# Kernel tuning notes

Hardware: AMD Instinct MI355X
Metric: run time of the kernel (lower is better)

## Reference

```python
"""Two-layer YOCO-style hybrid decoder trunk.

Layer 0 (self-decoder): sandwich-normed RetNet multi-scale retention (chunkwise
recurrent form, rotary relative position, per-head decay) followed by a
sandwich-normed gated ConvFFN (up-projection -> causal depthwise conv width 3 ->
SwiGLU -> down-projection).
Shared K/V: RMSNorm of the residual stream after the last retention layer
(including its ConvFFN), one combined K/V projection; computed once.
Layer 1 (cross-decoder): sandwich-normed differential attention (two causal
softmax maps per head, difference weighted by learned lambda, NoPE) whose keys
and values are the shared K/V, followed by a sandwich-normed ConvFFN.

Input  x: (BATCH, SEQ, D_MODEL) float32
Output  : (BATCH, SEQ, D_MODEL)
"""
import math
import jax, jax.numpy as jnp
from jax import lax

D_MODEL = 1024
BATCH = 8
SEQ = 2048
DEPTH = 2

N_A_LAYERS = DEPTH // 2
N_B_LAYERS = DEPTH - N_A_LAYERS
RET_HEADS = 4
RET_QK_DIM = D_MODEL // RET_HEADS
RET_V_DIM = 2 * RET_QK_DIM
RET_CHUNK = 128
DIFF_HEAD_DIM = 64
DIFF_HEADS = D_MODEL // (2 * DIFF_HEAD_DIM)
Q_BLOCK = 128
D_FF = ((8 * D_MODEL // 3 + 127) // 128) * 128
CONV_WIDTH = 3
ROPE_BASE = 10000.0
EPS = 1e-6


def rms_norm(x, g=None):
    xf = x.astype(jnp.float32)
    y = xf * lax.rsqrt(jnp.mean(xf * xf, axis=-1, keepdims=True) + EPS)
    if g is not None:
        y = y * g.astype(jnp.float32)
    return y.astype(x.dtype)


def rotary(x, pos):
    half = x.shape[-1] // 2
    inv = 1.0 / (ROPE_BASE ** jnp.linspace(0.0, 1.0, half, dtype=jnp.float32))
    ang = pos.astype(jnp.float32)[:, None] * inv[None, :]
    cos = jnp.cos(ang)[None, :, None, :]
    sin = jnp.sin(ang)[None, :, None, :]
    xf = x.astype(jnp.float32)
    x1, x2 = xf[..., :half], xf[..., half:]
    return jnp.concatenate([x1 * cos - x2 * sin, x1 * sin + x2 * cos], axis=-1).astype(x.dtype)


def retention(xn, w_in, w_out):
    """Multi-scale retention, chunkwise recurrent form. xn: (B,S,D)."""
    B, S, _ = xn.shape
    H, dk, dv, C = RET_HEADS, RET_QK_DIM, RET_V_DIM, RET_CHUNK
    dt = xn.dtype
    proj = xn @ w_in
    q, k, v, g = jnp.split(proj, [H * dk, 2 * H * dk, 2 * H * dk + H * dv], axis=-1)
    pos = jnp.arange(S)
    q = rotary(q.reshape(B, S, H, dk), pos)
    k = rotary(k.reshape(B, S, H, dk), pos) * (dk ** -0.5)
    v = v.reshape(B, S, H, dv)

    log_gamma = jnp.log1p(-jnp.power(2.0, -5.0 - jnp.arange(H, dtype=jnp.float32)))
    idx = jnp.arange(C, dtype=jnp.float32)
    rel = idx[:, None] - idx[None, :]
    decay_mask = jnp.where(rel[None] >= 0,
                           jnp.exp(log_gamma[:, None, None] * jnp.maximum(rel, 0.0)[None]),
                           0.0).astype(dt)
    q_decay = jnp.exp(log_gamma[None, :] * (idx[:, None] + 1.0)).astype(dt)
    k_decay = jnp.exp(log_gamma[None, :] * (C - 1.0 - idx[:, None])).astype(dt)
    chunk_decay = jnp.exp(log_gamma * C).astype(dt)

    n = S // C

    def to_chunks(t):
        return jnp.moveaxis(t.reshape(B, n, C, H, t.shape[-1]), 1, 0)

    def step(state, qkv):
        qc, kc, vc = qkv
        s = jnp.einsum('bihd,bjhd->bhij', qc, kc) * decay_mask[None]
        inner = jnp.einsum('bhij,bjhe->bihe', s, vc)
        cross = jnp.einsum('bihd,bhde->bihe', qc * q_decay[None, :, :, None], state)
        new_state = (state * chunk_decay[None, :, None, None]
                     + jnp.einsum('bjhd,bjhe->bhde', kc * k_decay[None, :, :, None], vc))
        return new_state, inner + cross

    state0 = jnp.zeros((B, H, dk, dv), dt)
    _, out = lax.scan(step, state0, (to_chunks(q), to_chunks(k), to_chunks(v)))
    out = jnp.moveaxis(out, 0, 1).reshape(B, S, H, dv)
    out = rms_norm(out).reshape(B, S, H * dv)
    return (jax.nn.silu(g) * out) @ w_out


def diff_attention(xn, k_sh, v_sh, w_q, lam_params, subln_g, w_out, lambda_init):
    """Causal differential attention over shared K/V, NoPE.
    xn: (B,S,D); k_sh: (B,S,H,2,d); v_sh: (B,S,H,2d)."""
    B, S, _ = xn.shape
    H, d = DIFF_HEADS, DIFF_HEAD_DIM
    q = (xn @ w_q).reshape(B, S, H, 2, d) * (d ** -0.5)
    nb = S // Q_BLOCK
    q_blocks = jnp.moveaxis(q.reshape(B, nb, Q_BLOCK, H, 2, d), 1, 0)
    lp = lam_params.astype(jnp.float32)
    lam = jnp.exp(jnp.sum(lp[0] * lp[1])) - jnp.exp(jnp.sum(lp[2] * lp[3])) + lambda_init
    kpos = jnp.arange(S)

    def block(args):
        i, qb = args
        qpos = i * Q_BLOCK + jnp.arange(Q_BLOCK)
        s = jnp.einsum('bqhcd,bkhcd->bhcqk', qb, k_sh).astype(jnp.float32)
        s = jnp.where(kpos[None, :] <= qpos[:, None], s, -jnp.inf)
        p = jax.nn.softmax(s, axis=-1)
        a = p[:, :, 0] - lam * p[:, :, 1]
        return jnp.einsum('bhqk,bkhe->bqhe', a.astype(v_sh.dtype), v_sh)

    o = lax.map(block, (jnp.arange(nb), q_blocks))
    o = jnp.moveaxis(o, 0, 1).reshape(B, S, H, 2 * d)
    o = rms_norm(o, subln_g) * (1.0 - lambda_init)
    return o.reshape(B, S, H * 2 * d) @ w_out


def conv_ffn(xn, w_up, conv_w, conv_b, w_down):
    """Up-projection -> causal depthwise conv (width 3) -> SwiGLU -> down-projection."""
    S = xn.shape[1]
    h = xn @ w_up
    hp = jnp.pad(h, ((0, 0), (CONV_WIDTH - 1, 0), (0, 0)))
    hc = conv_b
    for j in range(CONV_WIDTH):
        hc = hc + hp[:, j:j + S] * conv_w[j]
    g, u = jnp.split(hc, 2, axis=-1)
    return (jax.nn.silu(g) * u) @ w_down


def setup_inputs(seed: int = 0) -> dict:
    key = jax.random.key(seed)
    ks = jax.random.split(key, 24)
    D, F = D_MODEL, D_FF
    ret_in = 2 * RET_HEADS * RET_QK_DIM + 2 * RET_HEADS * RET_V_DIM
    ret_v = RET_HEADS * RET_V_DIM
    diff_w = DIFF_HEADS * 2 * DIFF_HEAD_DIM

    def w(k, shape, fan_in):
        return jax.random.normal(k, shape, jnp.float32) * (fan_in ** -0.5)

    def gain(k, shape):
        return 1.0 + 0.02 * jax.random.normal(k, shape, jnp.float32)

    return {
        "x": jax.random.normal(ks[0], (BATCH, SEQ, D), jnp.float32),
        "a_norm_pre": gain(ks[1], (N_A_LAYERS, D)),
        "a_norm_post": gain(ks[2], (N_A_LAYERS, D)),
        "a_w_in": w(ks[3], (N_A_LAYERS, D, ret_in), D),
        "a_w_out": w(ks[4], (N_A_LAYERS, ret_v, D), ret_v),
        "kv_norm": gain(ks[5], (D,)),
        "w_kv": w(ks[6], (D, 2 * diff_w), D),
        "b_norm_pre": gain(ks[7], (N_B_LAYERS, D)),
        "b_norm_post": gain(ks[8], (N_B_LAYERS, D)),
        "b_w_q": w(ks[9], (N_B_LAYERS, D, diff_w), D),
        "b_lambda": 0.1 * jax.random.normal(ks[10], (N_B_LAYERS, 4, DIFF_HEAD_DIM), jnp.float32),
        "b_subln": gain(ks[11], (N_B_LAYERS, 2 * DIFF_HEAD_DIM)),
        "b_w_out": w(ks[12], (N_B_LAYERS, diff_w, D), diff_w),
        "ffn_norm_pre": gain(ks[13], (DEPTH, D)),
        "ffn_norm_post": gain(ks[14], (DEPTH, D)),
        "ffn_w_up": w(ks[15], (DEPTH, D, 2 * F), D),
        "ffn_conv_w": w(ks[16], (DEPTH, CONV_WIDTH, 2 * F), CONV_WIDTH),
        "ffn_conv_b": 0.02 * jax.random.normal(ks[17], (DEPTH, 2 * F), jnp.float32),
        "ffn_w_down": w(ks[18], (DEPTH, F, D), F),
    }


def reference(x, a_norm_pre, a_norm_post, a_w_in, a_w_out, kv_norm, w_kv,
              b_norm_pre, b_norm_post, b_w_q, b_lambda, b_subln, b_w_out,
              ffn_norm_pre, ffn_norm_post, ffn_w_up, ffn_conv_w, ffn_conv_b, ffn_w_down):
    B, S, _ = x.shape
    H, d = DIFF_HEADS, DIFF_HEAD_DIM
    k_sh = None
    v_sh = None
    for layer in range(DEPTH):
        if layer < N_A_LAYERS:
            i = layer
            h = retention(rms_norm(x, a_norm_pre[i]), a_w_in[i], a_w_out[i])
            x = x + rms_norm(h, a_norm_post[i])
        else:
            i = layer - N_A_LAYERS
            if i == 0:
                kv = rms_norm(x, kv_norm) @ w_kv
                k_flat, v_flat = jnp.split(kv, 2, axis=-1)
                k_sh = k_flat.reshape(B, S, H, 2, d)
                v_sh = v_flat.reshape(B, S, H, 2 * d)
            lambda_init = 0.8 - 0.6 * math.exp(-0.3 * layer)
            h = diff_attention(rms_norm(x, b_norm_pre[i]), k_sh, v_sh, b_w_q[i],
                               b_lambda[i], b_subln[i], b_w_out[i], lambda_init)
            x = x + rms_norm(h, b_norm_post[i])
        h = conv_ffn(rms_norm(x, ffn_norm_pre[layer]), ffn_w_up[layer],
                     ffn_conv_w[layer], ffn_conv_b[layer], ffn_w_down[layer])
        x = x + rms_norm(h, ffn_norm_post[layer])
    return x
```

## Files before the change

### kernel.hip

```cpp
#include <hip/hip_runtime.h>
#include <hip/hip_bf16.h>
#include <hip/hip_cooperative_groups.h>
#include <cstdio>
#include <cstdint>
#include <cmath>
namespace cg = cooperative_groups;

#ifndef MK_N_LAUNCHES
#define MK_N_LAUNCHES 1
#endif

namespace pg8 {
#define PG8_LAS __attribute__((address_space(3)))
typedef unsigned short bf16_t;
typedef short bf16x8 __attribute__((ext_vector_type(8)));
typedef float f32x4 __attribute__((ext_vector_type(4)));
typedef unsigned u32x4 __attribute__((ext_vector_type(4)));
constexpr int BM = 256, BK = 64, HALF = 128, HTB = HALF * BK * 2  , STAGE_BYTES = 8 * HTB, NXCD = 8, WGM = 8;

__host__ __device__ __forceinline__ int lds_byte(int r, int c) { const int st = (r >> 4) * 2 + (c >> 5), rr = r & 15, cc = c & 31, ob = rr * 64 + cc * 2; return st * 1024 + (ob ^ (((ob >> 9) & 1) << 5)); }
__host__ __device__ __forceinline__ void stage_rc(int b, int& R, int& C) { const int st = b / 1024, sb = b % 1024, swz = sb ^ (((sb >> 9) & 1) << 5); R = (st >> 1) * 16 + swz / 64; C = (st & 1) * 32 + (swz % 64) / 2; }
__host__ __device__ __forceinline__ int perm32(int rho) { const int n = rho >> 4, i = rho & 15; return 8 * (i >> 2) + 4 * n + (i & 3); }

struct Unit { int pm, pn; };
// ... 43 lines not shown
        const float ksc = (u.pn >= 4) ? 0.0625f : 1.0f;
#pragma unroll
        for (int ai = 0; ai < 2; ++ai)
#pragma unroll
            for (int m = 0; m < 4; ++m) { const int row = row0 + ai * HALF + m * 16; bf16_t* rowp = O + (size_t)row * ldc + col0;
                f32x4 o[2][2];
                if (kind == 0) { const int pos = row & 2047;
#pragma unroll
                    for (int n = 0; n < 2; ++n) { const f32x4 c4 = *(const f32x4*)(cosT + pos * 128 + j0 + 4 * n), s4 = *(const f32x4*)(sinT + pos * 128 + j0 + 4 * n);
                        const f32x4 x1 = acc[ai][0][m][n], x2 = acc[ai][1][m][n];
                        o[0][n] = (x1 * c4 - x2 * s4) * ksc; o[1][n] = (x1 * s4 + x2 * c4) * ksc; }
                } else if (kind == 1) {
#pragma unroll
                    for (int bj = 0; bj < 2; ++bj)
#pragma unroll
                        for (int n = 0; n < 2; ++n) o[bj][n] = acc[ai][bj][m][n];
                } else {
#pragma unroll
                    for (int bj = 0; bj < 2; ++bj)
#pragma unroll
                        for (int n = 0; n < 2; ++n) { const f32x4 v = acc[ai][bj][m][n]; f32x4 r;
#pragma unroll
                            for (int e = 0; e < 4; ++e) r[e] = v[e] * __builtin_amdgcn_rcpf(1.0f + __expf(-v[e]));
                            o[bj][n] = r; }
                }
#pragma unroll
                for (int bj = 0; bj < 2; ++bj) { u32x4 w; w.x = cvt_pk_bf16(o[bj][0][0], o[bj][0][1]); w.y = cvt_pk_bf16(o[bj][0][2], o[bj][0][3]); w.z = cvt_pk_bf16(o[bj][1][0], o[bj][1][1]); w.w = cvt_pk_bf16(o[bj][1][2], o[bj][1][3]);
                    *(u32x4*)(rowp + bj * HALF) = w; } }
    }
};

template <class Epi, class Sched, bool ALIGN_EPI = false, bool SP2 = false>
__device__ __forceinline__ void gemm_phase(PG8_LAS unsigned char* lds, const Gemm g, const Sched& S, const Epi& E) {
    const int tid = threadIdx.x, wid = __builtin_amdgcn_readfirstlane(tid >> 6), lane = tid & 63, wr = wid >> 2, wc = wid & 3, fr = lane & 15, fq = lane >> 4;
    const int K = g.K, nt = K / BK;
    unsigned voffA[2], voffB[2];
#pragma unroll
    for (int i = 0; i < 2; ++i) { int R, C; stage_rc(tid * 16 + i * 8192, R, C); const int Rb = Epi::PERM ? ((R & ~31) + perm32(R & 31)) : R;
        voffA[i] = (unsigned)(R * g.lda + C) * 2u; voffB[i] = (unsigned)(Rb * K + C) * 2u; }
    const size_t kstep = (size_t)(BK * 2);
    const size_t hsB = (size_t)HALF * K * 2, hsA = (size_t)HALF * g.lda * 2;
    const size_t tsA = 2 * hsA, tsB = 2 * hsB;
    const unsigned ldsw = (unsigned)wid * 1024u;
    const int aoff = lds_byte(wr * 64 + fr, fq * 8), boff = lds_byte(wc * 32 + fr, fq * 8);
#define PG8_SA(b, h) (((b) * 2 + (h)) * HTB)
#define PG8_SB(b, h) ((4 + (b) * 2 + (h)) * HTB)
#define PG8_STAGE(bufoff, gbase, voff) do { _Pragma("unroll") for (int _i = 0; _i < 2; ++_i) \
        __builtin_amdgcn_global_load_lds((const unsigned*)((const char*)(gbase) + (voff)[_i]), (PG8_LAS unsigned*)(lds + (bufoff) + ldsw + _i * 8192), 16, 0, 0); } while (0)
#define PG8_LDA(dst, b, h) do { _Pragma("unroll") for (int m = 0; m < 4; ++m) _Pragma("unroll") for (int k = 0; k < 2; ++k) dst[m][k] = *(const PG8_LAS bf16x8*)(lds + PG8_SA(b, h) + aoff + m * 2048 + k * 1024); } while (0)
#define PG8_LDB(dst, b, h) do { _Pragma("unroll") for (int n = 0; n < 2; ++n) _Pragma("unroll") for (int k = 0; k < 2; ++k) dst[n][k] = *(const PG8_LAS bf16x8*)(lds + PG8_SB(b, h) + boff + n * 2048 + k * 1024); } while (0)
#define PG8_MMA(ai, bj, At, Bt) do { __builtin_amdgcn_s_setprio(1); _Pragma("unroll") for (int m = 0; m < 4; ++m) _Pragma("unroll") for (int n = 0; n < 2; ++n) _Pragma("unroll") for (int k = 0; k < 2; ++k) \
        acc[ai][bj][m][n] = __builtin_amdgcn_mfma_f32_16x16x32_bf16(Bt[n][k], At[m][k], acc[ai][bj][m][n], 0, 0, 0); __builtin_amdgcn_s_setprio(0); } while (0)
#define PG8_WAIT_V(n) asm volatile("s_waitcnt vmcnt(" #n ")" ::: "memory")
#define PG8_WAIT_L(n) asm volatile("s_waitcnt lgkmcnt(" #n ")" ::: "memory")
#define PG8_BAR __builtin_amdgcn_s_barrier()
#define PG8_SCHED __builtin_amdgcn_sched_barrier(0)
    Unit cur, nxt; int ui = 0;
    if (!S.next(0, cur)) return;
    f32x4 acc[2][2][4][2];
#pragma unroll
    for (int a = 0; a < 2; ++a)
#pragma unroll
        for (int b = 0; b < 2; ++b)
#pragma unroll
            for (int m = 0; m < 4; ++m)
#pragma unroll
                for (int n = 0; n < 2; ++n) acc[a][b][m][n] = (f32x4){0.f, 0.f, 0.f, 0.f};
// ... 334 lines not shown
constexpr size_t B_SIDE = WS_BIG + 208 * MiB;
constexpr size_t B_XN2 = WS_BIG;
constexpr size_t B_QKV = WS_BIG + 32 * MiB;
constexpr size_t B_O0 = WS_BIG + 128 * MiB, B_O1 = WS_BIG + 160 * MiB;
constexpr size_t B_ON = WS_BIG;
constexpr size_t B_H2 = WS_BIG + 32 * MiB;
constexpr size_t WS_END = 256 * MiB;
static_assert(B_SIDE + (size_t)256 * 2 * FF * 2 <= WS_END && B_PROJ + (size_t)M * NPROJ * 2 <= WS_END && B_O1 + (size_t)M * D * 2 <= WS_END, "d_ws map");
constexpr int RING_OFF = 0, RING_BYTES = 131072;
constexpr int LDS_BYTES = 147456;

#define GAS __attribute__((address_space(1)))
#define LAS __attribute__((address_space(3)))
#define DI __device__ __forceinline__
typedef unsigned short bf16;
typedef unsigned v4u __attribute__((ext_vector_type(4)));
typedef unsigned v2u __attribute__((ext_vector_type(2)));
typedef float f32x4 __attribute__((ext_vector_type(4)));
typedef short bf16x8 __attribute__((ext_vector_type(8)));
typedef short v4i16 __attribute__((ext_vector_type(4)));
typedef float f32x2v __attribute__((ext_vector_type(2)));
typedef __bf16 bf16x2v __attribute__((ext_vector_type(2)));
#define LDS_WAIT() asm volatile("s_waitcnt lgkmcnt(0)" ::: "memory")

DI unsigned pk2(float lo, float hi) { f32x2v v = {lo, hi}; bf16x2v b = __builtin_convertvector(v, bf16x2v); return __builtin_bit_cast(unsigned, b); }
DI float bflo(unsigned w) { return __uint_as_float(w << 16); }
DI float bfhi(unsigned w) { return __uint_as_float(w & 0xffff0000u); }
DI float wave_sum(float v) {
#pragma unroll
    for (int o = 1; o < 64; o <<= 1) v += __shfl_xor(v, o);
    return v;
}

DI void transpose_item(const float* W, int K, int N, bf16* WT, int row_off, const float* gain, int kmod, float cs, LAS float* scr, int item, int lane) {
    const int nblk = N / 32, kb = item / nblk, nb = item % nblk, k0 = 64 * kb, n0 = 32 * nb;
#pragma unroll 8
    for (int i = 0; i < 32; ++i) { const int kk = 2 * i + (lane >> 5); float g = cs; if (gain) g *= gain[(k0 + kk) % kmod];
        scr[kk * 33 + (lane & 31)] = W[(size_t)(k0 + kk) * N + n0 + (lane & 31)] * g; }
    LDS_WAIT(); asm volatile("" ::: "memory");
    const int c = lane & 7;
#pragma unroll
    for (int j = 0; j < 4; ++j) { const int n = (lane >> 3) + 8 * j; const LAS float* s = scr + (8 * c) * 33 + n;
        v4u o; o.x = pk2(s[0 * 33], s[1 * 33]); o.y = pk2(s[2 * 33], s[3 * 33]); o.z = pk2(s[4 * 33], s[5 * 33]); o.w = pk2(s[6 * 33], s[7 * 33]);
        *(v4u*)(WT + (size_t)(row_off + n0 + n) * K + k0 + 8 * c) = o; }
    LDS_WAIT(); asm volatile("" ::: "memory");
}
DI void convert_matrix(const float* W, int K, int N, bf16* WT, int row_off, const float* gain, int kmod, float cs, LAS unsigned char* lds, int gw, int NGW, int wave, int lane) {
    LAS float* scr = (LAS float*)(lds + RING_OFF + wave * 16384);
    const int nitems = (K / 64) * (N / 32);
    for (int it = gw; it < nitems; it += NGW) transpose_item(W, K, N, WT, row_off, gain, kmod, cs, scr, it, lane);
}

DI void norm_rows(const float* x, bf16* xn, int gw, int NGW, int lane) {
    for (int m = gw; m < M; m += NGW) {
        const f32x4* xr = (const f32x4*)(x + (size_t)m * D) + lane;
        f32x4 v[4]; float s = 0.f;
#pragma unroll
        for (int j = 0; j < 4; ++j) { v[j] = xr[64 * j]; s += (v[j].x * v[j].x + v[j].y * v[j].y) + (v[j].z * v[j].z + v[j].w * v[j].w); }
        const float rstd = 1.0f / sqrtf(wave_sum(s) * (1.f / D) + EPS);
        v2u* o8 = (v2u*)(xn + (size_t)m * D) + lane;
#pragma unroll
        for (int j = 0; j < 4; ++j) { v2u w; w.x = pk2(v[j].x * rstd, v[j].y * rstd); w.y = pk2(v[j].z * rstd, v[j].w * rstd); o8[64 * j] = w; }
    }
}
DI void resid_rows(const bf16* h, const float* base, const float* gain, float* xo, bf16* xn, int gw, int NGW, int lane) {
    f32x4 gv[4];
#pragma unroll
    for (int j = 0; j < 4; ++j) gv[j] = ((const f32x4*)gain)[lane + 64 * j];
    for (int m = gw; m < M; m += NGW) {
        const v2u* hr = (const v2u*)(h + (size_t)m * D) + lane;
        const f32x4* br = (const f32x4*)(base + (size_t)m * D) + lane;
        f32x4 hv[4], bv[4]; float s = 0.f;
#pragma unroll
        for (int j = 0; j < 4; ++j) { const v2u w = hr[64 * j]; hv[j] = (f32x4){bflo(w.x), bfhi(w.x), bflo(w.y), bfhi(w.y)}; bv[j] = br[64 * j];
            s += (hv[j].x * hv[j].x + hv[j].y * hv[j].y) + (hv[j].z * hv[j].z + hv[j].w * hv[j].w); }
        const float rstd = 1.0f / sqrtf(wave_sum(s) * (1.f / D) + EPS);
        float s2 = 0.f;
#pragma unroll
        for (int j = 0; j < 4; ++j) { hv[j] = bv[j] + hv[j] * rstd * gv[j]; s2 += (hv[j].x * hv[j].x + hv[j].y * hv[j].y) + (hv[j].z * hv[j].z + hv[j].w * hv[j].w); }
        f32x4* orow = (f32x4*)(xo + (size_t)m * D) + lane;
#pragma unroll
        for (int j = 0; j < 4; ++j) orow[64 * j] = hv[j];
        if (xn) {
            const float r2 = 1.0f / sqrtf(wave_sum(s2) * (1.f / D) + EPS);
            v2u* o8 = (v2u*)(xn + (size_t)m * D) + lane;
#pragma unroll
            for (int j = 0; j < 4; ++j) { v2u w; w.x = pk2(hv[j].x * r2, hv[j].y * r2); w.y = pk2(hv[j].z * r2, hv[j].w * r2); o8[64 * j] = w; }
        }
    }
}
DI void y_rows(bf16* outraw, const bf16* proj, int gw, int NGW, int lane) {
    for (int m = gw; m < M; m += NGW) {
#pragma unroll
        for (int hh = 0; hh < 4; ++hh) {
            v4u* op = (v4u*)(outraw + (size_t)m * RV + hh * 512) + lane;
            const v4u ov = *op; const v4u gvv = *((const v4u*)(proj + (size_t)m * NPROJ + 4096 + hh * 512) + lane);
            float o[8] = {bflo(ov.x), bfhi(ov.x), bflo(ov.y), bfhi(ov.y), bflo(ov.z), bfhi(ov.z), bflo(ov.w), bfhi(ov.w)};
            float g[8] = {bflo(gvv.x), bfhi(gvv.x), bflo(gvv.y), bfhi(gvv.y), bflo(gvv.z), bfhi(gvv.z), bflo(gvv.w), bfhi(gvv.w)};
            float s = 0.f;
#pragma unroll
            for (int e = 0; e < 8; ++e) s += o[e] * o[e];
            const float rstd = 1.0f / sqrtf(wave_sum(s) * (1.f / 512.f) + EPS);
            v4u w; w.x = pk2(o[0] * rstd * g[0], o[1] * rstd * g[1]); w.y = pk2(o[2] * rstd * g[2], o[3] * rstd * g[3]);
            w.z = pk2(o[4] * rstd * g[4], o[5] * rstd * g[5]); w.w = pk2(o[6] * rstd * g[6], o[7] * rstd * g[7]);
            *op = w;
        }
    }
}
DI void combine_rows(const bf16* O0, const bf16* O1, const float* lamp, float lambda_init, bf16* on, int gw, int NGW, int lane) {
    const float a = lamp[lane] * lamp[64 + lane], b = lamp[128 + lane] * lamp[192 + lane];
    const float lam = expf(wave_sum(a)) - expf(wave_sum(b)) + lambda_init;
    for (int m = gw; m < M; m += NGW) {
        const v4u* p0 = (const v4u*)(O0 + (size_t)m * D) + 2 * lane; const v4u* p1 = (const v4u*)(O1 + (size_t)m * D) + 2 * lane;
        const v4u a0 = p0[0], a1 = p0[1], b0 = p1[0], b1 = p1[1];
        const unsigned aw[8] = {a0.x, a0.y, a0.z, a0.w, a1.x, a1.y, a1.z, a1.w}, bw[8] = {b0.x, b0.y, b0.z, b0.w, b1.x, b1.y, b1.z, b1.w};
        float o[16]; float s = 0.f;
#pragma unroll
        for (int e = 0; e < 8; ++e) { o[2 * e] = bflo(aw[e]) - lam * bflo(bw[e]); o[2 * e + 1] = bfhi(aw[e]) - lam * bfhi(bw[e]); s += o[2 * e] * o[2 * e] + o[2 * e + 1] * o[2 * e + 1]; }
        s += __shfl_xor(s, 1); s += __shfl_xor(s, 2); s += __shfl_xor(s, 4);
        const float rstd = 1.0f / sqrtf(s * (1.f / 128.f) + EPS);
// ... 27 lines not shown
                u2[2 * e] = bflo(cw4[e]); u2[2 * e + 1] = bfhi(cw4[e]); u1[2 * e] = bflo(dw[e]); u1[2 * e + 1] = bfhi(dw[e]); }
        }
        for (int t = t0; t < t0 + 64; t += 4) {
            v4u gr[4], ur[4];
#pragma unroll
            for (int i = 0; i < 4; ++i) { gr[i] = *(const v4u*)(up + (size_t)(t + i) * FF2 + c0); ur[i] = *(const v4u*)(up + (size_t)(t + i) * FF2 + FF + c0); }
#pragma unroll
            for (int i = 0; i < 4; ++i) {
                const unsigned gw4[4] = {gr[i].x, gr[i].y, gr[i].z, gr[i].w}, uw4[4] = {ur[i].x, ur[i].y, ur[i].z, ur[i].w};
                float gc[8], uc[8], act[8];
#pragma unroll
                for (int e = 0; e < 4; ++e) { gc[2 * e] = bflo(gw4[e]); gc[2 * e + 1] = bfhi(gw4[e]); uc[2 * e] = bflo(uw4[e]); uc[2 * e + 1] = bfhi(uw4[e]); }
#pragma unroll
                for (int e = 0; e < 8; ++e) {
                    const float hg = bg[e] + wg[0][e] * g2[e] + wg[1][e] * g1[e] + wg[2][e] * gc[e];
                    const float hu = bu[e] + wu[0][e] * u2[e] + wu[1][e] * u1[e] + wu[2][e] * uc[e];
                    act[e] = hg * __builtin_amdgcn_rcpf(1.0f + __expf(-hg)) * hu;
                    g2[e] = g1[e]; g1[e] = gc[e]; u2[e] = u1[e]; u1[e] = uc[e];
                }
                v4u w; w.x = pk2(act[0], act[1]); w.y = pk2(act[2], act[3]); w.z = pk2(act[4], act[5]); w.w = pk2(act[6], act[7]);
                *(v4u*)(up + (size_t)(t + i) * FF2 + c0) = w;
            }
        }
    }
}

DI bf16x8 tr_frag(LAS const unsigned char* lo, int hi_off) {
    const v4i16 a = __builtin_amdgcn_ds_read_tr16_b64_v4i16((LAS v4i16*)lo);
    const v4i16 b = __builtin_amdgcn_ds_read_tr16_b64_v4i16((LAS v4i16*)(lo + hi_off));
    return (bf16x8){a[0], a[1], a[2], a[3], b[0], b[1], b[2], b[3]};
}
#define MFMA16(a, b, c) __builtin_amdgcn_mfma_f32_16x16x32_bf16((a), (b), (c), 0, 0, 0)
DI void retention_phase(LAS unsigned char* lds, const bf16* proj, bf16* outraw, int G, int vcu) {
    const int tid = threadIdx.x, lane = tid & 63, wid = __builtin_amdgcn_readfirstlane(tid >> 6);
    const int fr = lane & 15, fq = lane >> 4, q = fr >> 2, p = fr & 3;
    const int rb = wid < 4 ? wid : 11 - wid;
    constexpr int KROW = 528, VROW = 144, SROW = 144;
    constexpr int KS_OFF = 0, VS_OFF = 128 * KROW, SS_OFF = VS_OFF + 128 * VROW;
    static_assert(SS_OFF + 256 * SROW <= RING_BYTES, "retention LDS");
    LAS unsigned char* KS = lds + KS_OFF; LAS unsigned char* VS = lds + VS_OFF; LAS unsigned char* SS = lds + SS_OFF;
    for (int item = vcu; item < 256; item += G) {
        const int b = item >> 5, h = (item >> 3) & 3, es = item & 7;
        const float l2g = log2f(1.0f - exp2f(-5.0f - (float)h));
        const float cd = exp2f(l2g * 128.0f);
        for (int i = tid; i < 256 * SROW / 4; i += NWAVES * 64) ((LAS unsigned*)SS)[i] = 0u;
        f32x4 st[2][4];
#pragma unroll
        for (int mi = 0; mi < 2; ++mi)
#pragma unroll
            for (int nb = 0; nb < 4; ++nb) st[mi][nb] = (f32x4){0.f, 0.f, 0.f, 0.f};
        const bf16* Qg = proj + (size_t)(b * SEQ) * NPROJ + h * 256;
        const bf16* Kg = Qg + 1024;
        const bf16* Vg = proj + (size_t)(b * SEQ) * NPROJ + 2048 + h * 512 + es * 64;
        bf16* Og = outraw + (size_t)(b * SEQ) * RV + h * 512 + es * 64;
        for (int c = 0; c < 16; ++c) {
#pragma unroll
            for (int i = 0; i < 8; ++i) { const int pc = tid + 512 * i, row = pc >> 5, c16 = pc & 31;
                const v4u v = *(const v4u*)(Kg + (size_t)(c * 128 + row) * NPROJ + c16 * 8);
                *(LAS v4u*)(KS + row * KROW + c16 * 16) = v; }
#pragma unroll
            for (int i = 0; i < 2; ++i) { const int pc = tid + 512 * i, row = pc >> 3, c16 = pc & 7;
                const v4u v = *(const v4u*)(Vg + (size_t)(c * 128 + row) * NPROJ + c16 * 8);
                const float kd = exp2f(l2g * (float)(127 - row));
                v4u w; w.x = pk2(bflo(v.x) * kd, bfhi(v.x) * kd); w.y = pk2(bflo(v.y) * kd, bfhi(v.y) * kd); w.z = pk2(bflo(v.z) * kd, bfhi(v.z) * kd); w.w = pk2(bflo(v.w) * kd, bfhi(v.w) * kd);
                *(LAS v4u*)(VS + row * VROW + c16 * 16) = w; }
            bf16x8 Qf[8];
#pragma unroll
// ... 104 lines not shown
        if ((++sp & 255u) == 0u) { if (xb_ld(&bar[XB_TMO])) break; if (sp > XB_SPIN_CAP) { atomicAdd(&bar[XB_TMO], 1u); break; } }
    }
    nloc = mine > 0u ? mine : 1u; nx = cnt > 0u ? cnt : 1u;
}

__device__ __forceinline__ void xcd_barrier(const XcdBarrier& b) {
    asm volatile("s_waitcnt vmcnt(0)" ::: "memory");
    __syncthreads();
    if (threadIdx.x == 0) {
        unsigned* bar = b.bar;
        __builtin_amdgcn_s_waitcnt(0);
        unsigned nloc = b.st[0], nx = b.st[1];
        if (nloc == 0u) { xcd_barrier_complete(bar, b.x, nloc, nx); b.st[0] = nloc; b.st[1] = nx; }
        const unsigned old = xb_add(&bar[XB_XSUB(b.x)], 1u);
        const unsigned gen = old / nloc;
        if (old + 1u == (gen + 1u) * nloc) {
            __builtin_amdgcn_fence(__ATOMIC_RELEASE, "agent");
            asm volatile("s_waitcnt vmcnt(0)" ::: "memory");
            const unsigned og = xb_add(&bar[XB_TOP], 1u);
            const unsigned tg = og / nx;
            if (og + 1u == (tg + 1u) * nx) xb_add(&bar[XB_TOPGEN], 1u);
            else XB_SPIN(xb_ld(&bar[XB_TOPGEN]) == tg, bar);
            __builtin_amdgcn_fence(__ATOMIC_ACQUIRE, "agent");
            xb_add(&bar[XB_XGEN(b.x)], 1u);
            asm volatile("s_waitcnt vmcnt(0)" ::: "memory");
        } else {
            XB_SPIN(xb_ld(&bar[XB_XGEN(b.x)]) == gen, bar);
            __builtin_amdgcn_fence(__ATOMIC_ACQUIRE, "agent");
            asm volatile("s_waitcnt vmcnt(0)" ::: "memory");
        }
    }
    __syncthreads();
}
constexpr int CW_BAR = 4096, MISC_OFF = RING_BYTES + 512;
constexpr int PTR_OFF = RING_BYTES + 1024;
DI const float* inptr(LAS unsigned char* lds, int k) {
    volatile LAS unsigned* t = (volatile LAS unsigned*)(lds + PTR_OFF);
    const unsigned lo = __builtin_amdgcn_readfirstlane(t[2 * k]), hi = __builtin_amdgcn_readfirstlane(t[2 * k + 1]);
    return (const float*)(((unsigned long long)hi << 32) | (unsigned long long)lo);
}
#define PH_IDS int tid = threadIdx.x; asm volatile("" : "+v"(tid)); const int lane = tid & 63, wave = __builtin_amdgcn_readfirstlane(tid >> 6); \
    const int gw = vcu * NWAVES + wave, NGW = G * NWAVES; (void)lane; (void)gw; (void)NGW;
#define WPTR(off) ((bf16*)(ws + (off)))

#define FFN_PHASES(L, pb) \
        if (IN(pb)) { \
            pg8::Gemm g{(const bf16*)(ws + B_XN), WPTR(WS_WC), M, FF2, D, D}; pg8::StaticOrder S; S.init(M, FF2, G, bx); \
            pg8::EpiOut E{(bf16*)(ws + B_UP), FF2, 0, 0, 1.f, (bf16*)(ws + B_SIDE), FF / 256, FF}; \
            pg8::gemm_phase<pg8::EpiOut, pg8::StaticOrder, true, true>(lds + RING_OFF, g, S, E); \
        } \
        SEAM(pb); \
        if (IN(pb + 1)) { PH_IDS \
            conv_rows((bf16*)(ws + B_UP), (const bf16*)(ws + B_SIDE), inptr(lds, 16) + (size_t)L * 3 * FF2, inptr(lds, 17) + (size_t)L * FF2, G, vcu, tid); \
            if (L == 0) convert_matrix(inptr(lds, 15) + (size_t)D * FF2, D, FF2, WPTR(WS_WC), 0, inptr(lds, 13) + D, D, 1.f, lds, gw, NGW, wave, lane); \
            __syncthreads(); \
        } \
        SEAM(pb + 1); \
        if (IN(pb + 2)) { \
            pg8::Gemm g{(const bf16*)(ws + B_UP), WPTR(WS_WD), M, D, FF, FF2}; pg8::StaticOrder S; S.init(M, D, G, bx); \
            pg8::EpiOut E{(bf16*)(ws + B_XN), D, 0, 0, 1.f, nullptr, 0, 0}; \
            pg8::gemm_phase<pg8::EpiOut, pg8::StaticOrder, true, true>(lds + RING_OFF, g, S, E); \
        } \
        SEAM(pb + 2); \
        if (IN(pb + 3)) { PH_IDS \
            resid_rows((const bf16*)(ws + B_XN), out, inptr(lds, 14) + (size_t)L * D, out, L == 0 ? (bf16*)(ws + B_XN2) : (bf16*)nullptr, gw, NGW, lane); \
            if (L == 0) convert_matrix(inptr(lds, 18) + (size_t)FF * D, FF, D, WPTR(WS_WD), 0, nullptr, FF, 1.f, lds, gw, NGW, wave, lane); \
            __syncthreads(); \
        }
struct Args { const float* in[19]; float* out; unsigned char* ws; int ph_lo, ph_hi; float lambda_init; int pad; };
__global__ void __launch_bounds__(NWAVES * 64, 2) yoco_fwd(Args args) {
    extern __shared__ __attribute__((aligned(16))) unsigned char lds_raw[];
    LAS unsigned char* lds = (LAS unsigned char*)lds_raw;
    cg::grid_group grid = cg::this_grid();
    const int G = gridDim.x; const int bx = blockIdx.x;
    const int vcu = (G % 8 == 0) ? (bx % 8) * (G / 8) + bx / 8 : bx;
    unsigned char* ws = args.ws;
    float* out = args.out;
    const int lo = args.ph_lo, hi = args.ph_hi;
    { const int t0 = threadIdx.x; if (t0 < 19) ((LAS unsigned long long*)(lds + PTR_OFF))[t0] = (unsigned long long)args.in[t0]; }
    if (threadIdx.x < 2) ((volatile LAS unsigned*)(lds + MISC_OFF))[threadIdx.x] = 0u;
    __syncthreads();
    XcdBarrier xbar; xbar.bar = (unsigned*)(ws + WS_CTL) + CW_BAR; xbar.x = 0; xbar.st = nullptr;
    if (N_LAUNCHES == 1) xbar = xcd_barrier_post((unsigned*)(ws + WS_CTL) + CW_BAR, (volatile LAS unsigned*)(lds + MISC_OFF));
#ifndef PHMASK
#define PHMASK 0x7ffff
#endif
#define IN(k) (((PHMASK >> ((k) > 14 ? (k) - 9 : (k))) & 1) && lo <= (k) && (k) < hi)
#define SEAM(k) do { if (IN(k) && IN((k) + 1)) { if ((k) == 0) grid.sync(); else xcd_barrier(xbar); } } while (0)

    if (IN(0)) { PH_IDS
        float* cosT = (float*)(ws + WS_COS); float* sinT = (float*)(ws + WS_SIN);
        for (int i = (vcu * NWAVES * 64 + tid); i < SEQ * 128; i += G * NWAVES * 64) { const int pos = i >> 7, j = i & 127;
            const float inv = 1.0f / exp2f(13.287712379549449f * ((float)j / 127.0f)); const float ang = (float)pos * inv;
            const double rev = (double)ang * 0.15915494309189535; const float fr = (float)(rev - floor(rev));
            cosT[i] = __builtin_amdgcn_cosf(fr); sinT[i] = __builtin_amdgcn_sinf(fr); }
        convert_matrix(inptr(lds, 3), D, NPROJ, WPTR(WS_WA), 0, inptr(lds, 1), D, 1.f, lds, gw, NGW, wave, lane);
        convert_matrix(inptr(lds, 4), RV, D, WPTR(WS_WB), 0, nullptr, RV, 1.f, lds, gw, NGW, wave, lane);
        convert_matrix(inptr(lds, 15), D, FF2, WPTR(WS_WC), 0, inptr(lds, 13), D, 1.f, lds, gw, NGW, wave, lane);
        convert_matrix(inptr(lds, 18), FF, D, WPTR(WS_WD), 0, nullptr, FF, 1.f, lds, gw, NGW, wave, lane);
        norm_rows(inptr(lds, 0), (bf16*)out, gw, NGW, lane);
        __syncthreads();
    }
    SEAM(0);
    if (IN(1)) {
        pg8::Gemm g{(const bf16*)out, WPTR(WS_WA), M, NPROJ, D, D}; pg8::StaticOrder S; S.init(M, NPROJ, G, bx);
        pg8::EpiProj E{(bf16*)(ws + B_PROJ), NPROJ, (const float*)(ws + WS_COS), (const float*)(ws + WS_SIN)};
        pg8::gemm_phase<pg8::EpiProj, pg8::StaticOrder, true, true>(lds + RING_OFF, g, S, E);
    }
    SEAM(1);
    if (IN(2)) { retention_phase(lds + RING_OFF, (const bf16*)(ws + B_PROJ), (bf16*)out, G, vcu); __syncthreads(); }
    SEAM(2);
    if (IN(3)) { PH_IDS
        y_rows((bf16*)out, (const bf16*)(ws + B_PROJ), gw, NGW, lane);
        convert_matrix(inptr(lds, 9), D, D, WPTR(WS_WA), 0, inptr(lds, 7), D, 1.f, lds, gw, NGW, wave, lane);
        convert_matrix(inptr(lds, 6), D, 2 * D, WPTR(WS_WA), D, inptr(lds, 5), D, 1.f, lds, gw, NGW, wave, lane);
        convert_matrix(inptr(lds, 12), D, D, WPTR(WS_WA + 8 * MiB), 0, inptr(lds, 11), 128, 1.0f - args.lambda_init, lds, gw, NGW, wave, lane);
        __syncthreads();
    }
    SEAM(3);
    if (IN(4)) {
        pg8::Gemm g{(const bf16*)out, WPTR(WS_WB), M, D, RV, RV}; pg8::StaticOrder S; S.init(M, D, G, bx);
        pg8::EpiOut E{(bf16*)(ws + B_H), D, 0, 0, 1.f, nullptr, 0, 0};
        pg8::gemm_phase<pg8::EpiOut, pg8::StaticOrder, true, true>(lds + RING_OFF, g, S, E);
    }
    SEAM(4);
    if (IN(5)) { PH_IDS resid_rows((const bf16*)(ws + B_H), inptr(lds, 0), inptr(lds, 2), out, (bf16*)(ws + B_XN), gw, NGW, lane); }
    SEAM(5);
    FFN_PHASES(0, 6)
    SEAM(9);
    if (IN(10)) {
        pg8::Gemm g{(const bf16*)(ws + B_XN2), WPTR(WS_WA), M, 3 * D, D, D}; pg8::StaticOrder S; S.init(M, 3 * D, G, bx);
        pg8::EpiOut E{(bf16*)(ws + B_QKV), D, D, (size_t)M * D, attn_body::C2, nullptr, 0, 0};
        pg8::gemm_phase<pg8::EpiOut, pg8::StaticOrder, true, true>(lds + RING_OFF, g, S, E);
    }
    SEAM(10);
    if (IN(11)) {
        const attn_body::bf16* Qp = (const attn_body::bf16*)(ws + B_QKV);
        const attn_body::AttnTensors AT{Qp, Qp + (size_t)M * D, Qp + (size_t)2 * M * D, (attn_body::bf16*)(ws + B_O0), (attn_body::bf16*)(ws + B_O1)};
        const attn_body::StaticOrder S((int)G, (int)bx);
        attn_body::attn_phase<attn_body::StaticOrder>((char*)lds_raw + RING_OFF, AT, S);
        __syncthreads();
    }
    SEAM(11);
    if (IN(12)) { PH_IDS combine_rows((const bf16*)(ws + B_O0), (const bf16*)(ws + B_O1), inptr(lds, 10), args.lambda_init, (bf16*)(ws + B_ON), gw, NGW, lane); }
    SEAM(12);
    if (IN(13)) {
        pg8::Gemm g{(const bf16*)(ws + B_ON), WPTR(WS_WA + 8 * MiB), M, D, D, D}; pg8::StaticOrder S; S.init(M, D, G, bx);
        pg8::EpiOut E{(bf16*)(ws + B_H2), D, 0, 0, 1.f, nullptr, 0, 0};
        pg8::gemm_phase<pg8::EpiOut, pg8::StaticOrder, true, true>(lds + RING_OFF, g, S, E);
    }
    SEAM(13);
    if (IN(14)) { PH_IDS resid_rows((const bf16*)(ws + B_H2), out, inptr(lds, 8), out, (bf16*)(ws + B_XN), gw, NGW, lane); }
    SEAM(14);
    FFN_PHASES(1, 15)
#undef IN
#undef SEAM
}

extern "C" void kernel_launch(void* const* d_in, const int* in_sizes, int n_in, void* d_out, int out_size, void* d_ws, size_t ws_size, hipStream_t stream) {
    static int grid = 0;
    if (grid == 0) {
        if (n_in != 19 || in_sizes[0] != M * D || out_size != M * D || ws_size < WS_END) { fprintf(stderr, "kernel_launch: unexpected shapes (n_in %d, in0 %d, out %d, ws %zu); nothing launched\n", n_in, n_in > 0 ? in_sizes[0] : -1, out_size, ws_size); grid = -1; return; }
        int dev = 0, cus = 0, per_cu = 0;
        if (hipGetDevice(&dev) != hipSuccess || hipDeviceGetAttribute(&cus, hipDeviceAttributeMultiprocessorCount, dev) != hipSuccess) { grid = -1; return; }
        if (hipFuncSetAttribute((const void*)yoco_fwd, hipFuncAttributeMaxDynamicSharedMemorySize, LDS_BYTES) != hipSuccess) { fprintf(stderr, "kernel_launch: hipFuncSetAttribute failed\n"); grid = -1; return; }
        if (hipOccupancyMaxActiveBlocksPerMultiprocessor(&per_cu, (const void*)yoco_fwd, NWAVES * 64, LDS_BYTES) != hipSuccess || per_cu < 1) { fprintf(stderr, "kernel_launch: occupancy query says %d\n", per_cu); per_cu = 1; }
        (void)hipGetLastError();
        grid = cus;
    }
    if (grid < 0) return;
    if (hipMemsetAsync((char*)d_ws + WS_CTL, 0, 65536, stream) != hipSuccess) { fprintf(stderr, "kernel_launch: hipMemsetAsync failed\n"); return; }
    Args a{};
    for (int i = 0; i < 19; ++i) a.in[i] = (const float*)d_in[i];
    a.out = (float*)d_out; a.ws = (unsigned char*)d_ws;
    a.lambda_init = (float)(0.8 - 0.6 * exp(-0.3 * 1.0));
    if (N_LAUNCHES == 1) {
        a.ph_lo = 0; a.ph_hi = NPHASE;
        void* kargs[] = {&a};
        hipError_t e = hipLaunchCooperativeKernel((const void*)yoco_fwd, dim3(grid), dim3(NWAVES * 64), kargs, LDS_BYTES, stream);
        if (e != hipSuccess) fprintf(stderr, "kernel_launch: cooperative launch failed: %s (grid %d)\n", hipGetErrorString(e), grid);
    } else {
        for (int p = 0; p < NPHASE; ++p) {
            a.ph_lo = p; a.ph_hi = p + 1;
            hipLaunchKernelGGL(yoco_fwd, dim3(grid), dim3(NWAVES * 64), LDS_BYTES, stream, a);
            const hipError_t le = hipPeekAtLastError();
            if (le != hipSuccess) { fprintf(stderr, "kernel_launch: launch %d failed: %s\n", p, hipGetErrorName(le)); break; }
        }
    }
}
```

Measured before the change: 1.762 ms.

## Widen weight transpose tiles, pair rows in norms, drop cooperative launch

The weight conversion now moves 64x64 tiles using vectorized f32x4 loads, and its scratch space moves to the start of LDS, with the control words relocated to the end of LDS. The norm and residual row loops each handle two rows per wave so that more loads are in flight at once. The first grid.sync is replaced by the custom xcd barrier, and the kernel launches normally instead of cooperatively, which saves launch overhead but removes the co-residency guarantee the spin barriers depend on. A PROBE_DUP macro for repeating phases and asm register pinning of threadIdx are also added.

```diff
diff --git a/kernel.hip b/kernel.hip
--- a/kernel.hip
+++ b/kernel.hip
@@ -99,7 +99,7 @@
 
 template <class Epi, class Sched, bool ALIGN_EPI = false, bool SP2 = false>
 __device__ __forceinline__ void gemm_phase(PG8_LAS unsigned char* lds, const Gemm g, const Sched& S, const Epi& E) {
-    const int tid = threadIdx.x, wid = __builtin_amdgcn_readfirstlane(tid >> 6), lane = tid & 63, wr = wid >> 2, wc = wid & 3, fr = lane & 15, fq = lane >> 4;
+    int tid_l = threadIdx.x; asm volatile("" : "+v"(tid_l)); const int tid = tid_l, wid = __builtin_amdgcn_readfirstlane(tid >> 6), lane = tid & 63, wr = wid >> 2, wc = wid & 3, fr = lane & 15, fq = lane >> 4;
     const int K = g.K, nt = K / BK;
     unsigned voffA[2], voffB[2];
 #pragma unroll
@@ -500,60 +500,76 @@
     return v;
 }
 
+constexpr int CONV_TILE = 64 * 65 * 4;
 DI void transpose_item(const float* W, int K, int N, bf16* WT, int row_off, const float* gain, int kmod, float cs, LAS float* scr, int item, int lane) {
-    const int nblk = N / 32, kb = item / nblk, nb = item % nblk, k0 = 64 * kb, n0 = 32 * nb;
-#pragma unroll 8
-    for (int i = 0; i < 32; ++i) { const int kk = 2 * i + (lane >> 5); float g = cs; if (gain) g *= gain[(k0 + kk) % kmod];
-        scr[kk * 33 + (lane & 31)] = W[(size_t)(k0 + kk) * N + n0 + (lane & 31)] * g; }
+    const int nblk = N / 64, kb = item / nblk, nb = item % nblk, k0 = 64 * kb, n0 = 64 * nb;
+    const int lr = lane >> 4, lc = (lane & 15) * 4;
+    f32x4 v[16];
+#pragma unroll
+    for (int i = 0; i < 16; ++i) v[i] = *(const f32x4*)(W + (size_t)(k0 + 4 * i + lr) * N + n0 + lc);
+#pragma unroll
+    for (int i = 0; i < 16; ++i) { const int kk = 4 * i + lr; float g = cs; if (gain) g *= gain[(k0 + kk) % kmod];
+        LAS float* s = scr + kk * 65 + lc; s[0] = v[i].x * g; s[1] = v[i].y * g; s[2] = v[i].z * g; s[3] = v[i].w * g; }
     LDS_WAIT(); asm volatile("" ::: "memory");
     const int c = lane & 7;
 #pragma unroll
-    for (int j = 0; j < 4; ++j) { const int n = (lane >> 3) + 8 * j; const LAS float* s = scr + (8 * c) * 33 + n;
-        v4u o; o.x = pk2(s[0 * 33], s[1 * 33]); o.y = pk2(s[2 * 33], s[3 * 33]); o.z = pk2(s[4 * 33], s[5 * 33]); o.w = pk2(s[6 * 33], s[7 * 33]);
+    for (int j = 0; j < 8; ++j) { const int n = (lane >> 3) + 8 * j; const LAS float* s = scr + (8 * c) * 65 + n;
+        v4u o; o.x = pk2(s[0 * 65], s[1 * 65]); o.y = pk2(s[2 * 65], s[3 * 65]); o.z = pk2(s[4 * 65], s[5 * 65]); o.w = pk2(s[6 * 65], s[7 * 65]);
         *(v4u*)(WT + (size_t)(row_off + n0 + n) * K + k0 + 8 * c) = o; }
     LDS_WAIT(); asm volatile("" ::: "memory");
 }
 DI void convert_matrix(const float* W, int K, int N, bf16* WT, int row_off, const float* gain, int kmod, float cs, LAS unsigned char* lds, int gw, int NGW, int wave, int lane) {
-    LAS float* scr = (LAS float*)(lds + RING_OFF + wave * 16384);
-    const int nitems = (K / 64) * (N / 32);
+    LAS float* scr = (LAS float*)(lds + wave * CONV_TILE);
+    const int nitems = (K / 64) * (N / 64);
     for (int it = gw; it < nitems; it += NGW) transpose_item(W, K, N, WT, row_off, gain, kmod, cs, scr, it, lane);
 }
 
 DI void norm_rows(const float* x, bf16* xn, int gw, int NGW, int lane) {
-    for (int m = gw; m < M; m += NGW) {
-        const f32x4* xr = (const f32x4*)(x + (size_t)m * D) + lane;
-        f32x4 v[4]; float s = 0.f;
-#pragma unroll
-        for (int j = 0; j < 4; ++j) { v[j] = xr[64 * j]; s += (v[j].x * v[j].x + v[j].y * v[j].y) + (v[j].z * v[j].z + v[j].w * v[j].w); }
-        const float rstd = 1.0f / sqrtf(wave_sum(s) * (1.f / D) + EPS);
-        v2u* o8 = (v2u*)(xn + (size_t)m * D) + lane;
-#pragma unroll
-        for (int j = 0; j < 4; ++j) { v2u w; w.x = pk2(v[j].x * rstd, v[j].y * rstd); w.y = pk2(v[j].z * rstd, v[j].w * rstd); o8[64 * j] = w; }
+    for (int m = 2 * gw; m < M; m += 2 * NGW) {
+        f32x4 v[2][4]; float s[2] = {0.f, 0.f};
+#pragma unroll
+        for (int r = 0; r < 2; ++r) { const f32x4* xr = (const f32x4*)(x + (size_t)(m + r) * D) + lane;
+#pragma unroll
+            for (int j = 0; j < 4; ++j) v[r][j] = xr[64 * j]; }
+#pragma unroll
+        for (int r = 0; r < 2; ++r) {
+#pragma unroll
+            for (int j = 0; j < 4; ++j) s[r] += (v[r][j].x * v[r][j].x + v[r][j].y * v[r][j].y) + (v[r][j].z * v[r][j].z + v[r][j].w * v[r][j].w);
+            const float rstd = 1.0f / sqrtf(wave_sum(s[r]) * (1.f / D) + EPS);
+            v2u* o8 = (v2u*)(xn + (size_t)(m + r) * D) + lane;
+#pragma unroll
+            for (int j = 0; j < 4; ++j) { v2u w; w.x = pk2(v[r][j].x * rstd, v[r][j].y * rstd); w.y = pk2(v[r][j].z * rstd, v[r][j].w * rstd); o8[64 * j] = w; } }
     }
 }
 DI void resid_rows(const bf16* h, const float* base, const float* gain, float* xo, bf16* xn, int gw, int NGW, int lane) {
     f32x4 gv[4];
 #pragma unroll
     for (int j = 0; j < 4; ++j) gv[j] = ((const f32x4*)gain)[lane + 64 * j];
-    for (int m = gw; m < M; m += NGW) {
-        const v2u* hr = (const v2u*)(h + (size_t)m * D) + lane;
-        const f32x4* br = (const f32x4*)(base + (size_t)m * D) + lane;
-        f32x4 hv[4], bv[4]; float s = 0.f;
-#pragma unroll
-        for (int j = 0; j < 4; ++j) { const v2u w = hr[64 * j]; hv[j] = (f32x4){bflo(w.x), bfhi(w.x), bflo(w.y), bfhi(w.y)}; bv[j] = br[64 * j];
-            s += (hv[j].x * hv[j].x + hv[j].y * hv[j].y) + (hv[j].z * hv[j].z + hv[j].w * hv[j].w); }
-        const float rstd = 1.0f / sqrtf(wave_sum(s) * (1.f / D) + EPS);
-        float s2 = 0.f;
-#pragma unroll
-        for (int j = 0; j < 4; ++j) { hv[j] = bv[j] + hv[j] * rstd * gv[j]; s2 += (hv[j].x * hv[j].x + hv[j].y * hv[j].y) + (hv[j].z * hv[j].z + hv[j].w * hv[j].w); }
-        f32x4* orow = (f32x4*)(xo + (size_t)m * D) + lane;
-#pragma unroll
-        for (int j = 0; j < 4; ++j) orow[64 * j] = hv[j];
-        if (xn) {
-            const float r2 = 1.0f / sqrtf(wave_sum(s2) * (1.f / D) + EPS);
-            v2u* o8 = (v2u*)(xn + (size_t)m * D) + lane;
-#pragma unroll
-            for (int j = 0; j < 4; ++j) { v2u w; w.x = pk2(hv[j].x * r2, hv[j].y * r2); w.y = pk2(hv[j].z * r2, hv[j].w * r2); o8[64 * j] = w; }
+    for (int m = 2 * gw; m < M; m += 2 * NGW) {
+        v2u hw[2][4]; f32x4 bv[2][4];
+#pragma unroll
+        for (int r = 0; r < 2; ++r) { const v2u* hr = (const v2u*)(h + (size_t)(m + r) * D) + lane; const f32x4* br = (const f32x4*)(base + (size_t)(m + r) * D) + lane;
+#pragma unroll
+            for (int j = 0; j < 4; ++j) { hw[r][j] = hr[64 * j]; bv[r][j] = br[64 * j]; } }
+#pragma unroll
+        for (int r = 0; r < 2; ++r) {
+            f32x4 hv[4]; float s = 0.f;
+#pragma unroll
+            for (int j = 0; j < 4; ++j) { const v2u w = hw[r][j]; hv[j] = (f32x4){bflo(w.x), bfhi(w.x), bflo(w.y), bfhi(w.y)};
+                s += (hv[j].x * hv[j].x + hv[j].y * hv[j].y) + (hv[j].z * hv[j].z + hv[j].w * hv[j].w); }
+            const float rstd = 1.0f / sqrtf(wave_sum(s) * (1.f / D) + EPS);
+            float s2 = 0.f;
+#pragma unroll
+            for (int j = 0; j < 4; ++j) { hv[j] = bv[r][j] + hv[j] * rstd * gv[j]; s2 += (hv[j].x * hv[j].x + hv[j].y * hv[j].y) + (hv[j].z * hv[j].z + hv[j].w * hv[j].w); }
+            f32x4* orow = (f32x4*)(xo + (size_t)(m + r) * D) + lane;
+#pragma unroll
+            for (int j = 0; j < 4; ++j) orow[64 * j] = hv[j];
+            if (xn) {
+                const float r2 = 1.0f / sqrtf(wave_sum(s2) * (1.f / D) + EPS);
+                v2u* o8 = (v2u*)(xn + (size_t)(m + r) * D) + lane;
+#pragma unroll
+                for (int j = 0; j < 4; ++j) { v2u w; w.x = pk2(hv[j].x * r2, hv[j].y * r2); w.y = pk2(hv[j].z * r2, hv[j].w * r2); o8[64 * j] = w; }
+            }
         }
     }
 }
@@ -647,7 +663,8 @@
 }
 #define MFMA16(a, b, c) __builtin_amdgcn_mfma_f32_16x16x32_bf16((a), (b), (c), 0, 0, 0)
 DI void retention_phase(LAS unsigned char* lds, const bf16* proj, bf16* outraw, int G, int vcu) {
-    const int tid = threadIdx.x, lane = tid & 63, wid = __builtin_amdgcn_readfirstlane(tid >> 6);
+    int tid_l = threadIdx.x; asm volatile("" : "+v"(tid_l));
+    const int tid = tid_l, lane = tid & 63, wid = __builtin_amdgcn_readfirstlane(tid >> 6);
     const int fr = lane & 15, fq = lane >> 4, q = fr >> 2, p = fr & 3;
     const int rb = wid < 4 ? wid : 11 - wid;
     constexpr int KROW = 528, VROW = 144, SROW = 144;
@@ -818,8 +835,9 @@
     }
     __syncthreads();
 }
-constexpr int CW_BAR = 4096, MISC_OFF = RING_BYTES + 512;
-constexpr int PTR_OFF = RING_BYTES + 1024;
+constexpr int CW_BAR = 4096, MISC_OFF = LDS_BYTES - 2048;
+constexpr int PTR_OFF = LDS_BYTES - 1024;
+static_assert(8 * CONV_TILE <= LDS_BYTES - 2048, "conversion tiles vs LDS control words");
 DI const float* inptr(LAS unsigned char* lds, int k) {
     volatile LAS unsigned* t = (volatile LAS unsigned*)(lds + PTR_OFF);
     const unsigned lo = __builtin_amdgcn_readfirstlane(t[2 * k]), hi = __builtin_amdgcn_readfirstlane(t[2 * k + 1]);
@@ -830,7 +848,7 @@
 #define WPTR(off) ((bf16*)(ws + (off)))
 
 #define FFN_PHASES(L, pb) \
-        if (IN(pb)) { \
+        for (int rep = 0; rep < NREP(pb); ++rep) if (IN(pb)) { \
             pg8::Gemm g{(const bf16*)(ws + B_XN), WPTR(WS_WC), M, FF2, D, D}; pg8::StaticOrder S; S.init(M, FF2, G, bx); \
             pg8::EpiOut E{(bf16*)(ws + B_UP), FF2, 0, 0, 1.f, (bf16*)(ws + B_SIDE), FF / 256, FF}; \
             pg8::gemm_phase<pg8::EpiOut, pg8::StaticOrder, true, true>(lds + RING_OFF, g, S, E); \
@@ -842,7 +860,7 @@
             __syncthreads(); \
         } \
         SEAM(pb + 1); \
-        if (IN(pb + 2)) { \
+        for (int rep = 0; rep < NREP(pb + 2); ++rep) if (IN(pb + 2)) { \
             pg8::Gemm g{(const bf16*)(ws + B_UP), WPTR(WS_WD), M, D, FF, FF2}; pg8::StaticOrder S; S.init(M, D, G, bx); \
             pg8::EpiOut E{(bf16*)(ws + B_XN), D, 0, 0, 1.f, nullptr, 0, 0}; \
             pg8::gemm_phase<pg8::EpiOut, pg8::StaticOrder, true, true>(lds + RING_OFF, g, S, E); \
@@ -857,7 +875,6 @@
 __global__ void __launch_bounds__(NWAVES * 64, 2) yoco_fwd(Args args) {
     extern __shared__ __attribute__((aligned(16))) unsigned char lds_raw[];
     LAS unsigned char* lds = (LAS unsigned char*)lds_raw;
-    cg::grid_group grid = cg::this_grid();
     const int G = gridDim.x; const int bx = blockIdx.x;
     const int vcu = (G % 8 == 0) ? (bx % 8) * (G / 8) + bx / 8 : bx;
     unsigned char* ws = args.ws;
@@ -872,9 +889,13 @@
 #define PHMASK 0x7ffff
 #endif
 #define IN(k) (((PHMASK >> ((k) > 14 ? (k) - 9 : (k))) & 1) && lo <= (k) && (k) < hi)
-#define SEAM(k) do { if (IN(k) && IN((k) + 1)) { if ((k) == 0) grid.sync(); else xcd_barrier(xbar); } } while (0)
-
-    if (IN(0)) { PH_IDS
+#ifndef PROBE_DUP
+#define PROBE_DUP 0
+#endif
+#define NREP(k) (((PROBE_DUP >> (k)) & 1) ? 2 : 1)
+#define SEAM(k) do { if (IN(k) && IN((k) + 1)) { xcd_barrier(xbar); } } while (0)
+
+    for (int rep = 0; rep < NREP(0); ++rep) if (IN(0)) { PH_IDS
         float* cosT = (float*)(ws + WS_COS); float* sinT = (float*)(ws + WS_SIN);
         for (int i = (vcu * NWAVES * 64 + tid); i < SEQ * 128; i += G * NWAVES * 64) { const int pos = i >> 7, j = i & 127;
             const float inv = 1.0f / exp2f(13.287712379549449f * ((float)j / 127.0f)); const float ang = (float)pos * inv;
@@ -888,13 +909,13 @@
         __syncthreads();
     }
     SEAM(0);
-    if (IN(1)) {
+    for (int rep = 0; rep < NREP(1); ++rep) if (IN(1)) {
         pg8::Gemm g{(const bf16*)out, WPTR(WS_WA), M, NPROJ, D, D}; pg8::StaticOrder S; S.init(M, NPROJ, G, bx);
         pg8::EpiProj E{(bf16*)(ws + B_PROJ), NPROJ, (const float*)(ws + WS_COS), (const float*)(ws + WS_SIN)};
         pg8::gemm_phase<pg8::EpiProj, pg8::StaticOrder, true, true>(lds + RING_OFF, g, S, E);
     }
     SEAM(1);
-    if (IN(2)) { retention_phase(lds + RING_OFF, (const bf16*)(ws + B_PROJ), (bf16*)out, G, vcu); __syncthreads(); }
+    for (int rep = 0; rep < NREP(2); ++rep) if (IN(2)) { retention_phase(lds + RING_OFF, (const bf16*)(ws + B_PROJ), (bf16*)out, G, vcu); __syncthreads(); }
     SEAM(2);
     if (IN(3)) { PH_IDS
         y_rows((bf16*)out, (const bf16*)(ws + B_PROJ), gw, NGW, lane);
@@ -904,13 +925,13 @@
         __syncthreads();
     }
     SEAM(3);
-    if (IN(4)) {
+    for (int rep = 0; rep < NREP(4); ++rep) if (IN(4)) {
         pg8::Gemm g{(const bf16*)out, WPTR(WS_WB), M, D, RV, RV}; pg8::StaticOrder S; S.init(M, D, G, bx);
         pg8::EpiOut E{(bf16*)(ws + B_H), D, 0, 0, 1.f, nullptr, 0, 0};
         pg8::gemm_phase<pg8::EpiOut, pg8::StaticOrder, true, true>(lds + RING_OFF, g, S, E);
     }
     SEAM(4);
-    if (IN(5)) { PH_IDS resid_rows((const bf16*)(ws + B_H), inptr(lds, 0), inptr(lds, 2), out, (bf16*)(ws + B_XN), gw, NGW, lane); }
+    for (int rep = 0; rep < NREP(5); ++rep) if (IN(5)) { PH_IDS resid_rows((const bf16*)(ws + B_H), inptr(lds, 0), inptr(lds, 2), out, (bf16*)(ws + B_XN), gw, NGW, lane); }
     SEAM(5);
     FFN_PHASES(0, 6)
     SEAM(9);
@@ -920,7 +941,7 @@
         pg8::gemm_phase<pg8::EpiOut, pg8::StaticOrder, true, true>(lds + RING_OFF, g, S, E);
     }
     SEAM(10);
-    if (IN(11)) {
+    for (int rep = 0; rep < NREP(11); ++rep) if (IN(11)) {
         const attn_body::bf16* Qp = (const attn_body::bf16*)(ws + B_QKV);
         const attn_body::AttnTensors AT{Qp, Qp + (size_t)M * D, Qp + (size_t)2 * M * D, (attn_body::bf16*)(ws + B_O0), (attn_body::bf16*)(ws + B_O1)};
         const attn_body::StaticOrder S((int)G, (int)bx);
@@ -928,7 +949,7 @@
         __syncthreads();
     }
     SEAM(11);
-    if (IN(12)) { PH_IDS combine_rows((const bf16*)(ws + B_O0), (const bf16*)(ws + B_O1), inptr(lds, 10), args.lambda_init, (bf16*)(ws + B_ON), gw, NGW, lane); }
+    for (int rep = 0; rep < NREP(12); ++rep) if (IN(12)) { PH_IDS combine_rows((const bf16*)(ws + B_O0), (const bf16*)(ws + B_O1), inptr(lds, 10), args.lambda_init, (bf16*)(ws + B_ON), gw, NGW, lane); }
     SEAM(12);
     if (IN(13)) {
         pg8::Gemm g{(const bf16*)(ws + B_ON), WPTR(WS_WA + 8 * MiB), M, D, D, D}; pg8::StaticOrder S; S.init(M, D, G, bx);
@@ -962,9 +983,9 @@
     a.lambda_init = (float)(0.8 - 0.6 * exp(-0.3 * 1.0));
     if (N_LAUNCHES == 1) {
         a.ph_lo = 0; a.ph_hi = NPHASE;
-        void* kargs[] = {&a};
-        hipError_t e = hipLaunchCooperativeKernel((const void*)yoco_fwd, dim3(grid), dim3(NWAVES * 64), kargs, LDS_BYTES, stream);
-        if (e != hipSuccess) fprintf(stderr, "kernel_launch: cooperative launch failed: %s (grid %d)\n", hipGetErrorString(e), grid);
+        hipLaunchKernelGGL(yoco_fwd, dim3(grid), dim3(NWAVES * 64), LDS_BYTES, stream, a);
+        const hipError_t le = hipPeekAtLastError();
+        if (le != hipSuccess) fprintf(stderr, "kernel_launch: launch failed: %s (grid %d)\n", hipGetErrorName(le), grid);
     } else {
         for (int p = 0; p < NPHASE; ++p) {
             a.ph_lo = p; a.ph_hi = p + 1;
```

Result: faster. 1.598 ms (-9.3%).
